# Kernel tuning notes

Measured on AMD Instinct MI355X. Metric: run time of the kernel, lower is better.

Reference implementation:

```python
"""Hybrid decoder block with parallel head groups (Hymba-style integration).

One layer of a pre-norm residual trunk:
  h   = RMSNorm(x)
  u   = h @ W_in  (single combined projection, columns partitioned between mixers)
  A   : gated short convolution (LFM2 style)  y_A = B * conv3(C * v)
  B   : Griffin recurrent block   y_B = RG-LRU(conv4(x_r)) * gelu(g)
  x   = x + concat[RMSNorm(y_A), RMSNorm(y_B)] @ W_out
  x   = x + relu(RMSNorm(x) @ W1)^2 @ W2
  out = RMSNorm(x)
Input  x: (BATCH, SEQ, D_MODEL) float32.
Output  : (BATCH, SEQ, D_MODEL).
"""
import jax, jax.numpy as jnp
from jax import lax

D_MODEL = 1024
BATCH = 8
SEQ = 4096
DEPTH = 1

HEAD_DIM = 64
CONV_WIDTH = D_MODEL // 2
CONV_K = 3
LRU_WIDTH = D_MODEL
LRU_HEADS = LRU_WIDTH // HEAD_DIM
LRU_CONV_K = 4
LRU_C = 8.0
MIX_WIDTH = CONV_WIDTH + LRU_WIDTH
IN_COLS = 3 * CONV_WIDTH + 2 * LRU_WIDTH
D_FF = 4 * D_MODEL
EPS = 1e-6


def rmsnorm(x, g):
    xf = x.astype(jnp.float32)
    y = xf * lax.rsqrt(jnp.mean(xf * xf, axis=-1, keepdims=True) + EPS)
    return (y * g.astype(jnp.float32)).astype(x.dtype)


def causal_dwconv(x, w):
    k_len = w.shape[0]
    s = x.shape[1]
    xp = jnp.pad(x, ((0, 0), (k_len - 1, 0), (0, 0)))
    y = w[0] * xp[:, 0:s]
    for k in range(1, k_len):
        y = y + w[k] * xp[:, k:k + s]
    return y


def block_diag_linear(x, w, b):
    bt, s, _ = x.shape
    xh = x.reshape(bt, s, LRU_HEADS, HEAD_DIM)
    y = jnp.einsum('bshi,hij->bshj', xh, w).reshape(bt, s, LRU_WIDTH)
    return y + b


def rg_lru(x, w_a, b_a, w_x, b_x, lam):
    r = jax.nn.sigmoid(block_diag_linear(x, w_a, b_a).astype(jnp.float32))
    i = jax.nn.sigmoid(block_diag_linear(x, w_x, b_x).astype(jnp.float32))
    log_a = -LRU_C * r * jax.nn.softplus(-lam.astype(jnp.float32))
    a = jnp.exp(log_a)
    mult = jnp.sqrt(-jnp.expm1(2.0 * log_a))
    bx = mult * (i * x.astype(jnp.float32))

    def combine(lhs, rhs):
        a1, b1 = lhs
        a2, b2 = rhs
        return a1 * a2, a2 * b1 + b2

    _, h = lax.associative_scan(combine, (a, bx), axis=1)
    return h.astype(x.dtype)


def setup_inputs(seed: int = 0) -> dict:
    key = jax.random.key(seed)
    ks = jax.random.split(key, 20)
    L = DEPTH
    nrm = jax.random.normal
    x = nrm(ks[0], (BATCH, SEQ, D_MODEL), jnp.float32)
    norm_mix_g = 1.0 + 0.02 * nrm(ks[1], (L, D_MODEL), jnp.float32)
    w_in = nrm(ks[2], (L, D_MODEL, IN_COLS), jnp.float32) * D_MODEL ** -0.5
    conv_w = nrm(ks[3], (L, CONV_K, CONV_WIDTH), jnp.float32) * CONV_K ** -0.5
    rnn_conv_w = nrm(ks[4], (L, LRU_CONV_K, LRU_WIDTH), jnp.float32) * LRU_CONV_K ** -0.5
    rnn_conv_b = 0.01 * nrm(ks[5], (L, LRU_WIDTH), jnp.float32)
    w_a = nrm(ks[6], (L, LRU_HEADS, HEAD_DIM, HEAD_DIM), jnp.float32) * HEAD_DIM ** -0.5
    b_a = 0.01 * nrm(ks[7], (L, LRU_WIDTH), jnp.float32)
    w_x = nrm(ks[8], (L, LRU_HEADS, HEAD_DIM, HEAD_DIM), jnp.float32) * HEAD_DIM ** -0.5
    b_x = 0.01 * nrm(ks[9], (L, LRU_WIDTH), jnp.float32)
    a_c = jax.random.uniform(ks[10], (L, LRU_WIDTH), jnp.float32, 0.9, 0.999)
    s = a_c ** (1.0 / LRU_C)
    lru_lambda = jnp.log(s) - jnp.log1p(-s)
    g_norm_conv = 1.0 + 0.02 * nrm(ks[11], (L, CONV_WIDTH), jnp.float32)
    g_norm_rnn = 1.0 + 0.02 * nrm(ks[12], (L, LRU_WIDTH), jnp.float32)
    w_out = nrm(ks[13], (L, MIX_WIDTH, D_MODEL), jnp.float32) * MIX_WIDTH ** -0.5
    norm_mlp_g = 1.0 + 0.02 * nrm(ks[14], (L, D_MODEL), jnp.float32)
    w_mlp_in = nrm(ks[15], (L, D_MODEL, D_FF), jnp.float32) * D_MODEL ** -0.5
    w_mlp_out = nrm(ks[16], (L, D_FF, D_MODEL), jnp.float32) * D_FF ** -0.5
    final_norm_g = 1.0 + 0.02 * nrm(ks[17], (D_MODEL,), jnp.float32)
    return {"x": x, "norm_mix_g": norm_mix_g, "w_in": w_in, "conv_w": conv_w,
            "rnn_conv_w": rnn_conv_w, "rnn_conv_b": rnn_conv_b,
            "w_a": w_a, "b_a": b_a, "w_x": w_x, "b_x": b_x,
            "lru_lambda": lru_lambda, "g_norm_conv": g_norm_conv,
            "g_norm_rnn": g_norm_rnn, "w_out": w_out, "norm_mlp_g": norm_mlp_g,
            "w_mlp_in": w_mlp_in, "w_mlp_out": w_mlp_out,
            "final_norm_g": final_norm_g}


def reference(x, norm_mix_g, w_in, conv_w, rnn_conv_w, rnn_conv_b, w_a, b_a,
              w_x, b_x, lru_lambda, g_norm_conv, g_norm_rnn, w_out,
              norm_mlp_g, w_mlp_in, w_mlp_out, final_norm_g):
    split_pts = [CONV_WIDTH, 2 * CONV_WIDTH, 3 * CONV_WIDTH,
                 3 * CONV_WIDTH + LRU_WIDTH]
    for l in range(DEPTH):
        h = rmsnorm(x, norm_mix_g[l])
        u = jnp.einsum('bsd,dc->bsc', h, w_in[l])
        gate_b, gate_c, v, x_r, g = jnp.split(u, split_pts, axis=-1)
        y_conv = gate_b * causal_dwconv(gate_c * v, conv_w[l])
        xr = causal_dwconv(x_r, rnn_conv_w[l]) + rnn_conv_b[l]
        y_rnn = rg_lru(xr, w_a[l], b_a[l], w_x[l], b_x[l], lru_lambda[l])
        y_rnn = y_rnn * jax.nn.gelu(g)
        y = jnp.concatenate([rmsnorm(y_conv, g_norm_conv[l]),
                             rmsnorm(y_rnn, g_norm_rnn[l])], axis=-1)
        x = x + jnp.einsum('bsc,cd->bsd', y, w_out[l])
        h = rmsnorm(x, norm_mlp_g[l])
        z = jnp.square(jax.nn.relu(jnp.einsum('bsd,df->bsf', h, w_mlp_in[l])))
        x = x + jnp.einsum('bsf,fd->bsd', z, w_mlp_out[l])
    return rmsnorm(x, final_norm_g)
```

## Files before the change

kernel.hip:

```cpp
#include <hip/hip_runtime.h>
#include <cstdio>
#include <cstdint>

__device__ __forceinline__ float xsum16(float v) { return v + __builtin_bit_cast(float, __builtin_amdgcn_ds_swizzle(__builtin_bit_cast(int, v), 0x401F)); }
__device__ __forceinline__ float xsum32(float v) { const unsigned u = __builtin_bit_cast(unsigned, v); const auto r = __builtin_amdgcn_permlane32_swap(u, u, false, false);
    return __builtin_bit_cast(float, (unsigned)r[0]) + __builtin_bit_cast(float, (unsigned)r[1]); }
template <int CTRL> __device__ __forceinline__ float dpp0f(float v) { return __builtin_bit_cast(float, __builtin_amdgcn_update_dpp(0, __builtin_bit_cast(int, v), CTRL, 0xf, 0xf, false)); }
__device__ __forceinline__ float wave_sum_all(float v) {
    v += dpp0f<0xB1>(v); v += dpp0f<0x4E>(v); v += dpp0f<0x141>(v); v += dpp0f<0x140>(v);
    return xsum32(xsum16(v));
}
namespace pg8 {
#define PG8_LAS __attribute__((address_space(3)))
typedef unsigned short bf16_t;
typedef short bf16x8 __attribute__((ext_vector_type(8)));
typedef float f32x4 __attribute__((ext_vector_type(4)));
typedef unsigned u32x4 __attribute__((ext_vector_type(4)));
constexpr int BM = 256, BK = 64, HALF = 128, HTB = HALF * BK * 2  , STAGE_BYTES = 8 * HTB, NXCD = 8, WGM = 8;

__host__ __device__ __forceinline__ int lds_byte(int r, int c) { const int st = (r >> 4) * 2 + (c >> 5), rr = r & 15, cc = c & 31, ob = rr * 64 + cc * 2; return st * 1024 + (ob ^ (((ob >> 9) & 1) << 5)); }
__host__ __device__ __forceinline__ void stage_rc(int b, int& R, int& C) { const int st = b / 1024, sb = b % 1024, swz = sb ^ (((sb >> 9) & 1) << 5); R = (st >> 1) * 16 + swz / 64; C = (st & 1) * 32 + (swz % 64) / 2; }
__host__ __device__ __forceinline__ int perm32(int rho) { const int n = rho >> 4, i = rho & 15; return 8 * (i >> 2) + 4 * n + (i & 3); }

struct Unit { int pm, pn; };
struct Gemm { const bf16_t* A; const bf16_t* Bt; int M, N, K; };

struct StaticOrder {
    int nM, nN, nwg, G, c;
    __host__ __device__ void init(int M, int N, int G_, int c_) { nM = M / BM; nN = N / BM; nwg = nM * nN; G = G_; c = c_; }
    __host__ __device__ bool next(int i, Unit& u) const {
        const long L = (long)i * G + c; if (L >= nwg) return false;
        int wgid = (int)L; { const int q = nwg / NXCD, r = nwg % NXCD, xcd = wgid % NXCD, off = wgid / NXCD; wgid = (xcd < r ? xcd * (q + 1) : r * (q + 1) + (xcd - r) * q) + off; }
        const int nig = WGM * nN, gid = wgid / nig, fm = gid * WGM, gsz = (nM - fm) < WGM ? (nM - fm) : WGM;
        u.pm = fm + ((wgid % nig) % gsz); u.pn = (wgid % nig) / gsz; return true;
    }
    __device__ __forceinline__ void a_ready(const Unit&) const {}
    __device__ __forceinline__ void done(const Unit&) const {}
};

__device__ __forceinline__ unsigned cvt_pk_bf16(float lo, float hi) { unsigned r; asm volatile("v_cvt_pk_bf16_f32 %0, %1, %2" : "=v"(r) : "v"(lo), "v"(hi)); return r; }
typedef float f32x2 __attribute__((ext_vector_type(2)));
typedef unsigned u32x2 __attribute__((ext_vector_type(2)));
struct EpiStoreBf16 {
    static constexpr bool PERM = true, AFTER_DRAIN = false;
    bf16_t* O; int ldc;
    __device__ __forceinline__ void operator()(const f32x4 (&acc)[2][2][4][2], const Unit& u, int wr, int wc, int fr, int fq) const {
        const int row0 = u.pm * BM + wr * 64 + fr; const int col0 = u.pn * BM + wc * 32 + 8 * fq;
#pragma unroll
        for (int ai = 0; ai < 2; ++ai)
#pragma unroll
            for (int m = 0; m < 4; ++m) { bf16_t* rowp = O + (size_t)(row0 + ai * HALF + m * 16) * ldc + col0;
#pragma unroll
                for (int bj = 0; bj < 2; ++bj) { const f32x4 v0 = acc[ai][bj][m][0], v1 = acc[ai][bj][m][1];
                    u32x4 w; w.x = cvt_pk_bf16(v0[0], v0[1]); w.y = cvt_pk_bf16(v0[2], v0[3]); w.z = cvt_pk_bf16(v1[0], v1[1]); w.w = cvt_pk_bf16(v1[2], v1[3]);
                    *(u32x4*)(rowp + bj * HALF) = w; } }
    }
};
struct EpiRelu2 {
    static constexpr bool PERM = true, AFTER_DRAIN = false;
    bf16_t* O; int ldc; const float* ss; float inv_n, eps;
    __device__ __forceinline__ void operator()(const f32x4 (&acc)[2][2][4][2], const Unit& u, int wr, int wc, int fr, int fq) const {
        const int row0 = u.pm * BM + wr * 64 + fr; const int col0 = u.pn * BM + wc * 32 + 8 * fq;
#pragma unroll
        for (int ai = 0; ai < 2; ++ai)
#pragma unroll
            for (int m = 0; m < 4; ++m) { const int row = row0 + ai * HALF + m * 16;
                const f32x4 p = *(const f32x4*)(ss + (size_t)row * 16 + 4 * fq);
                float s = (p[0] + p[1]) + (p[2] + p[3]); s = xsum32(xsum16(s));
                const float rstd = 1.0f / sqrtf(s * inv_n + eps);
                bf16_t* rowp = O + (size_t)row * ldc + col0;
#pragma unroll
                for (int bj = 0; bj < 2; ++bj) { f32x4 v0 = acc[ai][bj][m][0] * rstd, v1 = acc[ai][bj][m][1] * rstd;
#pragma unroll
                    for (int e = 0; e < 4; ++e) { const float a0 = fmaxf(v0[e], 0.f), a1 = fmaxf(v1[e], 0.f); v0[e] = a0 * a0; v1[e] = a1 * a1; }
                    u32x4 w; w.x = cvt_pk_bf16(v0[0], v0[1]); w.y = cvt_pk_bf16(v0[2], v0[3]); w.z = cvt_pk_bf16(v1[0], v1[1]); w.w = cvt_pk_bf16(v1[2], v1[3]);
                    *(u32x4*)(rowp + bj * HALF) = w; } }
    }
};
struct EpiResid {
    static constexpr bool PERM = false, AFTER_DRAIN = false;
    const float* base; float* out; bf16_t* xb; const f32x2* rs; float* ss; int ldc;
    __device__ __forceinline__ void rescale(f32x4 (&acc)[2][2][4][2], const Unit& u, int wr, int fr) const {
#pragma unroll
        for (int ai = 0; ai < 2; ++ai)
#pragma unroll
            for (int m = 0; m < 4; ++m) { const int row = u.pm * BM + ai * HALF + wr * 64 + m * 16 + fr; const float f = rs[row].x;
#pragma unroll
                for (int bj = 0; bj < 2; ++bj)
#pragma unroll
                    for (int n = 0; n < 2; ++n) acc[ai][bj][m][n] = acc[ai][bj][m][n] * f; }
    }
    __device__ __forceinline__ void operator()(const f32x4 (&acc)[2][2][4][2], const Unit& u, int wr, int wc, int fr, int fq) const {
        const int col0 = u.pn * BM + wc * 32 + 4 * fq;
#pragma unroll
        for (int ai = 0; ai < 2; ++ai)
#pragma unroll
            for (int m = 0; m < 4; ++m) { const int row = u.pm * BM + ai * HALF + wr * 64 + m * 16 + fr; const size_t off = (size_t)row * ldc + col0;
                const float sc = rs ? rs[row].y : 1.0f; float q = 0.f;
#pragma unroll
                for (int bj = 0; bj < 2; ++bj)
#pragma unroll
                    for (int n = 0; n < 2; ++n) { const f32x4 bs = *(const f32x4*)(base + off + bj * HALF + n * 16); const f32x4 o = bs + acc[ai][bj][m][n] * sc;
                        *(f32x4*)(out + off + bj * HALF + n * 16) = o; q += (o[0] * o[0] + o[1] * o[1]) + (o[2] * o[2] + o[3] * o[3]);
                        if (xb) { u32x2 w; w.x = cvt_pk_bf16(o[0], o[1]); w.y = cvt_pk_bf16(o[2], o[3]); *(u32x2*)(xb + off + bj * HALF + n * 16) = w; } }
                q = xsum32(xsum16(q));
                if (fq == 0) ss[(size_t)row * 16 + 4 * u.pn + wc] = q;
                if (m & 1) asm volatile("" ::: "memory"); }
    }
};
template <class Epi, class Sched, bool ALIGN_EPI = false, bool SP2 = false, int RST = -1>
__device__ __forceinline__ void gemm_phase(PG8_LAS unsigned char* lds, const Gemm g, const Sched& S, const Epi& E) {
    int tid_ = __builtin_amdgcn_readfirstlane(threadIdx.x >> 6) * 64 + (int)__lane_id(); asm volatile("" : "+v"(tid_));
    const int tid = tid_, wid = __builtin_amdgcn_readfirstlane(tid >> 6), lane = tid & 63, wr = wid >> 2, wc = wid & 3, fr = lane & 15, fq = lane >> 4;
    const int K = g.K, nt = K / BK;
    unsigned voffA[2], voffB[2];
#pragma unroll
    for (int i = 0; i < 2; ++i) { int R, C; stage_rc(tid * 16 + i * 8192, R, C); const int Rb = Epi::PERM ? ((R & ~31) + perm32(R & 31)) : R;
        voffA[i] = (unsigned)(R * K + C) * 2u; voffB[i] = (unsigned)(Rb * K + C) * 2u; }
    const size_t kstep = (size_t)(BK * 2);
    const size_t hstep = (size_t)HALF * K * 2;
    const size_t tstep = 2 * hstep;
    const unsigned ldsw = (unsigned)wid * 1024u;
    const int aoff = lds_byte(wr * 64 + fr, fq * 8), boff = lds_byte(wc * 32 + fr, fq * 8);
#define PG8_SA(b, h) (((b) * 2 + (h)) * HTB)
#define PG8_SB(b, h) ((4 + (b) * 2 + (h)) * HTB)
#define PG8_STAGE(bufoff, gbase, voff) do { _Pragma("unroll") for (int _i = 0; _i < 2; ++_i) \
        __builtin_amdgcn_global_load_lds((const unsigned*)((const char*)(gbase) + (voff)[_i]), (PG8_LAS unsigned*)(lds + (bufoff) + ldsw + _i * 8192), 16, 0, 0); } while (0)
#define PG8_LDA(dst, b, h) do { _Pragma("unroll") for (int m = 0; m < 4; ++m) _Pragma("unroll") for (int k = 0; k < 2; ++k) dst[m][k] = *(const PG8_LAS bf16x8*)(lds + PG8_SA(b, h) + aoff + m * 2048 + k * 1024); } while (0)
#define PG8_LDB(dst, b, h) do { _Pragma("unroll") for (int n = 0; n < 2; ++n) _Pragma("unroll") for (int k = 0; k < 2; ++k) dst[n][k] = *(const PG8_LAS bf16x8*)(lds + PG8_SB(b, h) + boff + n * 2048 + k * 1024); } while (0)
#define PG8_MMA(ai, bj, At, Bt) do { __builtin_amdgcn_s_setprio(1); _Pragma("unroll") for (int m = 0; m < 4; ++m) _Pragma("unroll") for (int n = 0; n < 2; ++n) _Pragma("unroll") for (int k = 0; k < 2; ++k) \
        acc[ai][bj][m][n] = __builtin_amdgcn_mfma_f32_16x16x32_bf16(Bt[n][k], At[m][k], acc[ai][bj][m][n], 0, 0, 0); __builtin_amdgcn_s_setprio(0); } while (0)
#define PG8_WAIT_V(n) asm volatile("s_waitcnt vmcnt(" #n ")" ::: "memory")
#define PG8_WAIT_L(n) asm volatile("s_waitcnt lgkmcnt(" #n ")" ::: "memory")
#define PG8_BAR __builtin_amdgcn_s_barrier()
#define PG8_SCHED __builtin_amdgcn_sched_barrier(0)
    Unit cur, nxt; int ui = 0;
    if (!S.next(0, cur)) return;
    f32x4 acc[2][2][4][2];
#pragma unroll
    for (int a = 0; a < 2; ++a)
#pragma unroll
        for (int b = 0; b < 2; ++b)
#pragma unroll
            for (int m = 0; m < 4; ++m)
#pragma unroll
                for (int n = 0; n < 2; ++n) acc[a][b][m][n] = (f32x4){0.f, 0.f, 0.f, 0.f};
    bf16x8 At[4][2], B0[2][2], B1[2][2];
    const char* cA = (const char*)g.A + (size_t)cur.pm * tstep; const char* cB = (const char*)g.Bt + (size_t)cur.pn * tstep;
    S.a_ready(cur);
    if constexpr (SP2) {
        PG8_STAGE(PG8_SB(0, 0), cB, voffB); PG8_STAGE(PG8_SB(0, 1), cB + hstep, voffB); PG8_STAGE(PG8_SA(0, 0), cA, voffA); PG8_STAGE(PG8_SA(0, 1), cA + hstep, voffA);
        if (wr == 1) PG8_BAR;
        PG8_WAIT_V(2); PG8_BAR;
        PG8_STAGE(PG8_SB(1, 0), cB + kstep, voffB); PG8_STAGE(PG8_SA(1, 0), cA + kstep, voffA); PG8_STAGE(PG8_SB(1, 1), cB + hstep + kstep, voffB);
        PG8_WAIT_V(6); PG8_BAR;
    } else {
        PG8_STAGE(PG8_SB(0, 0), cB, voffB); PG8_STAGE(PG8_SA(0, 0), cA, voffA); PG8_STAGE(PG8_SB(0, 1), cB + hstep, voffB); PG8_STAGE(PG8_SA(0, 1), cA + hstep, voffA);
        if (wr == 1) PG8_BAR;
        PG8_WAIT_V(4); PG8_BAR;
        PG8_STAGE(PG8_SB(1, 0), cB + kstep, voffB); PG8_STAGE(PG8_SA(1, 0), cA + kstep, voffA); PG8_STAGE(PG8_SB(1, 1), cB + hstep + kstep, voffB);
        PG8_WAIT_V(6); PG8_BAR;
    }
    for (;;) {
        const bool has_next = S.next(ui + 1, nxt);
        const char* nA = has_next ? (const char*)g.A + (size_t)nxt.pm * tstep : cA; const char* nB = has_next ? (const char*)g.Bt + (size_t)nxt.pn * tstep : cB;
        for (int t = 0; t < nt; t += 2) {
            const bool last = (t == nt - 2);
            if constexpr (RST >= 0) { if (t == RST) E.rescale(acc, cur, wr, fr); }
            const char* a1 = cA + (size_t)(t + 1) * kstep;
            const char* a2 = last ? nA : cA + (size_t)(t + 2) * kstep; const char* b2 = last ? nB : cB + (size_t)(t + 2) * kstep;
            const char* a3 = a2 + kstep; const char* b3 = b2 + kstep;
            if (last && has_next) S.a_ready(nxt);
            if constexpr (SP2) {
            PG8_LDB(B0, 0, 0); PG8_LDB(B1, 0, 1); PG8_SCHED; PG8_LDA(At, 0, 0); PG8_STAGE(PG8_SA(1, 1), a1 + hstep, voffA);
            PG8_WAIT_V(8); PG8_WAIT_L(0); PG8_BAR; PG8_MMA(0, 0, At, B0); PG8_MMA(0, 1, At, B1); PG8_BAR; PG8_SCHED;
            PG8_LDA(At, 0, 1); PG8_STAGE(PG8_SB(0, 0), b2, voffB); PG8_STAGE(PG8_SB(0, 1), b2 + hstep, voffB); PG8_STAGE(PG8_SA(0, 0), a2, voffA);
            PG8_WAIT_V(8); PG8_WAIT_L(0); PG8_BAR; PG8_MMA(1, 0, At, B0); PG8_MMA(1, 1, At, B1); PG8_BAR; PG8_SCHED;
            PG8_LDB(B0, 1, 0); PG8_LDB(B1, 1, 1); PG8_SCHED; PG8_LDA(At, 1, 0); PG8_STAGE(PG8_SA(0, 1), a2 + hstep, voffA);
            PG8_WAIT_V(8); PG8_WAIT_L(0); PG8_BAR; PG8_MMA(0, 0, At, B0); PG8_MMA(0, 1, At, B1); PG8_BAR; PG8_SCHED;
            PG8_LDA(At, 1, 1); PG8_STAGE(PG8_SB(1, 0), b3, voffB); PG8_STAGE(PG8_SB(1, 1), b3 + hstep, voffB); PG8_STAGE(PG8_SA(1, 0), a3, voffA);
            PG8_WAIT_V(8); PG8_WAIT_L(0); PG8_BAR; PG8_MMA(1, 0, At, B0); PG8_MMA(1, 1, At, B1); PG8_BAR; PG8_SCHED;
            } else {
            PG8_LDB(B0, 0, 0); PG8_SCHED; PG8_LDA(At, 0, 0); PG8_STAGE(PG8_SA(1, 1), a1 + hstep, voffA);
            PG8_WAIT_L(8); PG8_BAR; PG8_WAIT_L(0); PG8_MMA(0, 0, At, B0); PG8_BAR; PG8_SCHED;
            PG8_LDB(B1, 0, 1); PG8_STAGE(PG8_SB(0, 0), b2, voffB);
            PG8_BAR; PG8_WAIT_L(0); PG8_MMA(0, 1, At, B1); PG8_BAR;
            PG8_LDA(At, 0, 1); PG8_STAGE(PG8_SA(0, 0), a2, voffA);
            PG8_BAR; PG8_WAIT_L(0); PG8_MMA(1, 0, At, B0); PG8_BAR; PG8_SCHED;
            PG8_STAGE(PG8_SB(0, 1), b2 + hstep, voffB);
            PG8_WAIT_V(6); PG8_BAR; PG8_MMA(1, 1, At, B1); PG8_BAR;
            PG8_LDB(B0, 1, 0); PG8_SCHED; PG8_LDA(At, 1, 0); PG8_STAGE(PG8_SA(0, 1), a2 + hstep, voffA);
            PG8_WAIT_L(8); PG8_BAR; PG8_WAIT_L(0); PG8_MMA(0, 0, At, B0); PG8_BAR; PG8_SCHED;
            PG8_LDB(B1, 1, 1); PG8_STAGE(PG8_SB(1, 0), b3, voffB);
            PG8_BAR; PG8_WAIT_L(0); PG8_MMA(0, 1, At, B1); PG8_BAR;
            PG8_LDA(At, 1, 1); PG8_STAGE(PG8_SA(1, 0), a3, voffA);
            PG8_BAR; PG8_WAIT_L(0); PG8_MMA(1, 0, At, B0); PG8_BAR; PG8_SCHED;
            PG8_STAGE(PG8_SB(1, 1), b3 + hstep, voffB);
            PG8_WAIT_V(6); PG8_BAR; PG8_MMA(1, 1, At, B1); PG8_BAR;
            }
        }
        if constexpr (ALIGN_EPI) { if (wr == 0) PG8_BAR; }
        if constexpr (!Epi::AFTER_DRAIN) { E(acc, cur, wr, wc, fr, fq); S.done(cur); }
        if (!has_next) break;
#pragma unroll
        for (int a = 0; a < 2; ++a)
#pragma unroll
            for (int b = 0; b < 2; ++b)
#pragma unroll
                for (int m = 0; m < 4; ++m)
#pragma unroll
                    for (int n = 0; n < 2; ++n) acc[a][b][m][n] = (f32x4){0.f, 0.f, 0.f, 0.f};
        cur = nxt; cA = nA; cB = nB; ++ui;
        if constexpr (ALIGN_EPI) { if (wr == 1) PG8_BAR; }
    }
    PG8_WAIT_V(0);
    if constexpr (!ALIGN_EPI) { if (wr == 0) PG8_BAR; }
    PG8_BAR;
    if constexpr (Epi::AFTER_DRAIN) { E.fused(acc, cur, wr, wc, fr, fq, lds, wid, lane); S.done(cur); }
#undef PG8_SA
#undef PG8_SB
#undef PG8_STAGE
#undef PG8_LDA
#undef PG8_LDB
#undef PG8_MMA
#undef PG8_WAIT_V
#undef PG8_WAIT_L
#undef PG8_BAR
#undef PG8_SCHED
}
}
constexpr int NWAVES = 8;
constexpr int BATCH = 8, SEQ = 4096, D = 1024, CW = 512, LW = 1024, MIXW = CW + LW, INC = 3 * CW + 2 * LW, FF = 4096, NH = 16;
constexpr int M = BATCH * SEQ;
constexpr int COL_GB = 0, COL_GC = CW, COL_V = 2 * CW, COL_XR = 3 * CW, COL_G = 3 * CW + LW;
constexpr float EPS = 1e-6f;
constexpr int TCH = 128, NCHUNK = SEQ / TCH;
constexpr size_t MiB = 1u << 20;
constexpr int CW_BAR = 4096; constexpr size_t CTL_ZERO_BYTES = 64 * 1024;
constexpr size_t WS_WIN = 2 * MiB, WS_WOUT = 10 * MiB, WS_W1 = 14 * MiB, WS_W2 = 22 * MiB;
constexpr size_t WS_WF = 30 * MiB;
constexpr size_t WS_NSP = 30 * MiB + 512 * 1024;
constexpr size_t WS_SUMA = 31 * MiB, WS_SUMH = 32 * MiB;
constexpr size_t WS_RS = 33 * MiB;
constexpr size_t WS_SS1 = 34 * MiB, WS_SS2 = 36 * MiB;
constexpr size_t WS_XN = 40 * MiB;
constexpr size_t WS_U = 104 * MiB;
constexpr size_t WS_Y = 328 * MiB;
constexpr size_t WS_Z = 104 * MiB;
constexpr size_t WS_END = 424 * MiB;
static_assert(WS_XN + (size_t)M * D * 2 <= WS_U && WS_U + (size_t)M * INC * 2 <= WS_Y && WS_Y + (size_t)M * MIXW * 2 <= WS_END && WS_Z + (size_t)M * FF * 2 <= WS_END, "d_ws map");
static_assert(WS_WIN + (size_t)INC * D * 2 <= WS_WOUT && WS_WOUT + (size_t)D * MIXW * 2 <= WS_W1 && WS_W1 + (size_t)FF * D * 2 <= WS_W2 && WS_W2 + (size_t)FF * D * 2 <= WS_WF, "weights map");
constexpr int RING_BYTES = 131072;
constexpr int LDS_BYTES = 147456;
constexpr int L_RCW = 0, L_RCB = 16384, L_BA = 20480, L_BX = 24576, L_NSP = 28672, L_CW = 32768, L_SSA = 38912, L_SSB = 43008, L_MIX_END = 51200;

#define LAS __attribute__((address_space(3)))
typedef unsigned short bf16;
// ... 154 lines not shown
                const unsigned gw_ = gwd[i >> 1];
                const float g = (i & 1) ? bf_hi(gw_) : bf_lo(gw_);
                const float u3 = 1.5957691216f * (g + 0.044715f * g * g * g);
                const float yv = bv * (g * sigm(u3));
                yv4[j] = yv; q2 = fmaf(yv, yv, q2);
            }
        }
        if (PASS == 1) { yo[2 * n] = pk2(yv4[0], yv4[1]); yo[2 * n + 1] = pk2(yv4[2], yv4[3]); }
    }
    if (PASS == 1) {
        v4u* dst = (v4u*)yrow; dst[0] = (v4u){yo[0], yo[1], yo[2], yo[3]}; dst[1] = (v4u){yo[4], yo[5], yo[6], yo[7]};
        q2 = xsum32(xsum16(q2));
        if (fq == 0) ((LAS float*)(lds + L_SSB))[tok * 16 + h] = q2;
    }
}

__device__ __forceinline__ void conv_tile(LAS unsigned char* lds, const v4u (&gc)[2], const v4u (&vv)[2], const v4u (&gb)[2], float (&pp)[16], bf16* yrow, int ca0, int fr, int fq, int tok, int wave) {
    const unsigned cwd[8] = {gc[0].x, gc[0].y, gc[0].z, gc[0].w, gc[1].x, gc[1].y, gc[1].z, gc[1].w};
    const unsigned vwd[8] = {vv[0].x, vv[0].y, vv[0].z, vv[0].w, vv[1].x, vv[1].y, vv[1].z, vv[1].w};
    const unsigned bwd[8] = {gb[0].x, gb[0].y, gb[0].z, gb[0].w, gb[1].x, gb[1].y, gb[1].z, gb[1].w};
    unsigned yo[8]; float q2 = 0.f;
#pragma unroll
    for (int q = 0; q < 4; ++q) {
        const f32x4 w0 = *(const LAS f32x4*)(lds + L_CW + (0 * CW + ca0 + 4 * q) * 4), w1 = *(const LAS f32x4*)(lds + L_CW + (1 * CW + ca0 + 4 * q) * 4), w2 = *(const LAS f32x4*)(lds + L_CW + (2 * CW + ca0 + 4 * q) * 4);
        float y4[4];
#pragma unroll
        for (int e = 0; e < 4; ++e) { const int i = 4 * q + e; const unsigned cwd_ = cwd[i >> 1], vwd_ = vwd[i >> 1], bwd_ = bwd[i >> 1];
            const float p = (i & 1) ? bf_hi(cwd_) * bf_hi(vwd_) : bf_lo(cwd_) * bf_lo(vwd_);
            const float s1 = SHIFT_F(1, p, pp[i]), s2 = SHIFT_F(2, p, pp[i]);
            pp[i] = p;
            const float yv = ((i & 1) ? bf_hi(bwd_) : bf_lo(bwd_)) * fmaf(w2[e], p, fmaf(w1[e], s1, w0[e] * s2));
            y4[e] = yv; q2 = fmaf(yv, yv, q2); }
        yo[2 * q] = pk2(y4[0], y4[1]); yo[2 * q + 1] = pk2(y4[2], y4[3]);
    }
    v4u* dst = (v4u*)yrow; dst[0] = (v4u){yo[0], yo[1], yo[2], yo[3]}; dst[1] = (v4u){yo[4], yo[5], yo[6], yo[7]};
    q2 = xsum32(xsum16(q2));
    if (fq == 0) ((LAS float*)(lds + L_SSA))[tok * 8 + wave] = q2;
}

template <int PASS>
__device__ __forceinline__ void mixer_unit(LAS unsigned char* lds, const MixP& P, int b, int c, int wave, int lane, int tid) {
    const size_t rowbase = (size_t)b * SEQ;
    const size_t row0 = rowbase + (size_t)c * TCH;
    const size_t prow0 = c > 0 ? row0 - 16 : row0;
    constexpr int NT = TCH / 16;
#pragma unroll 1
    for (int hl = 0; hl < 2; ++hl) {
        int lane_w = (int)__lane_id(); asm volatile("" : "+v"(lane_w));
        const int fr = lane_w & 15, fq = lane_w >> 4;
        const int h = wave * 2 + hl, ch0 = 64 * h + 16 * fq;
        const int loffU = fr * INC + 16 * fq, loffY = fr * MIXW + 16 * fq;
        float hc[16], ac[16];
#pragma unroll
        for (int i = 0; i < 16; ++i) { hc[i] = 0.f; ac[i] = 1.f; }
        if (PASS == 1) {
            const bool v0 = fr < c, v1 = (16 + fr) < c;
            const size_t o0 = ((size_t)(b * NCHUNK + (v0 ? fr : 0))) * LW + ch0, o1 = ((size_t)(b * NCHUNK + (v1 ? 16 + fr : 0))) * LW + ch0;
#pragma unroll
            for (int q = 0; q < 4; ++q) {
                const f32x4 a0 = *(const f32x4*)(P.SUMA + o0 + 4 * q), h0 = *(const f32x4*)(P.SUMH + o0 + 4 * q), a1 = *(const f32x4*)(P.SUMA + o1 + 4 * q), h1 = *(const f32x4*)(P.SUMH + o1 + 4 * q);
#pragma unroll
                for (int e = 0; e < 4; ++e) {
                    float a = v0 ? a0[e] : 1.f, hh = v0 ? h0[e] : 0.f, a2 = v1 ? a1[e] : 1.f, h2 = v1 ? h1[e] : 0.f;
                    DPP_COMBINE(0x111, hh, a) DPP_COMBINE(0x112, hh, a) DPP_COMBINE(0x114, hh, a) DPP_COMBINE(0x118, hh, a)
                    DPP_COMBINE(0x111, h2, a2) DPP_COMBINE(0x112, h2, a2) DPP_COMBINE(0x114, h2, a2) DPP_COMBINE(0x118, h2, a2)
                    hc[4 * q + e] = fmaf(a2, hh, h2);
                }
            }
            asm volatile("" ::: "memory");
        }
        bf16x8 WA[4][2], WX[4][2];
#pragma unroll
        for (int n = 0; n < 4; ++n)
#pragma unroll
            for (int s = 0; s < 2; ++s) {
                WA[n][s] = *(const bf16x8*)(P.WF + ((size_t)((((h * 2 + 0) * 4 + n) * 2 + s) * 64 + lane_w)) * 8);
                WX[n][s] = *(const bf16x8*)(P.WF + ((size_t)((((h * 2 + 1) * 4 + n) * 2 + s) * 64 + lane_w)) * 8); }
        v4u xp[2], xc[2], xn[2], gcur[2], gnx[2];
        ld2(xp, P.U + (prow0 * INC + COL_XR + 64 * h) + loffU);
        if (c == 0) { xp[0] = (v4u){0u, 0u, 0u, 0u}; xp[1] = xp[0]; }
        ld2(xc, P.U + (row0 * INC + COL_XR + 64 * h) + loffU);
        gcur[0] = (v4u){0u, 0u, 0u, 0u}; gcur[1] = gcur[0]; gnx[0] = gcur[0]; gnx[1] = gcur[0];
        if (PASS == 1) ld2(gcur, P.U + (row0 * INC + COL_G + 64 * h) + loffU);
#pragma unroll 1
        for (int m = 0; m < NT; ++m) {
            const int mn = (m + 1 < NT) ? m + 1 : m;
            const bf16* nrow = P.U + ((row0 + 16 * mn) * INC + 64 * h);
            ld2(xn, nrow + COL_XR + loffU);
            if (PASS == 1) ld2(gnx, nrow + COL_G + loffU);
            asm volatile("" ::: "memory");
            lru_tile<PASS>(lds, xc, xp, gcur, WA, WX, hc, ac, P.Y + ((row0 + 16 * m) * MIXW + CW + 64 * h) + loffY, ch0, fr, fq, 16 * m + fr, h);
            xp[0] = xc[0]; xp[1] = xc[1]; xc[0] = xn[0]; xc[1] = xn[1]; gcur[0] = gnx[0]; gcur[1] = gnx[1];
        }
        if (PASS == 0) {
            if (fr == 15) { const size_t o = ((size_t)(b * NCHUNK + c)) * LW + ch0;
#pragma unroll
                for (int q = 0; q < 4; ++q) { *(f32x4*)(P.SUMA + o + 4 * q) = (f32x4){ac[4 * q], ac[4 * q + 1], ac[4 * q + 2], ac[4 * q + 3]};
                                              *(f32x4*)(P.SUMH + o + 4 * q) = (f32x4){hc[4 * q], hc[4 * q + 1], hc[4 * q + 2], hc[4 * q + 3]}; } }
        }
    }
    if (PASS == 1) {
        int lane_c = (int)__lane_id(); asm volatile("" : "+v"(lane_c));
        const int fr = lane_c & 15, fq = lane_c >> 4;
        const int ca0 = 64 * wave + 16 * fq;
        const int loffU = fr * INC + 16 * fq, loffY = fr * MIXW + 16 * fq;
        float pp[16];
        { v4u c_[2], v_[2]; ld2(c_, P.U + (prow0 * INC + COL_GC + 64 * wave) + loffU); ld2(v_, P.U + (prow0 * INC + COL_V + 64 * wave) + loffU);
          const unsigned cwd[8] = {c_[0].x, c_[0].y, c_[0].z, c_[0].w, c_[1].x, c_[1].y, c_[1].z, c_[1].w}; const unsigned vwd[8] = {v_[0].x, v_[0].y, v_[0].z, v_[0].w, v_[1].x, v_[1].y, v_[1].z, v_[1].w};
#pragma unroll
          for (int i = 0; i < 16; ++i) { const float p = (i & 1) ? bf_hi(cwd[i >> 1]) * bf_hi(vwd[i >> 1]) : bf_lo(cwd[i >> 1]) * bf_lo(vwd[i >> 1]); pp[i] = (c == 0) ? 0.f : p; } }
        v4u gc[2], vv[2], gb[2], gcn[2], vvn[2], gbn[2];
        { const bf16* r0 = P.U + (row0 * INC + 64 * wave); ld2(gc, r0 + COL_GC + loffU); ld2(vv, r0 + COL_V + loffU); ld2(gb, r0 + COL_GB + loffU); }
#pragma unroll 1
        for (int m = 0; m < NT; ++m) {
            const int mn = (m + 1 < NT) ? m + 1 : m;
            const bf16* nrow = P.U + ((row0 + 16 * mn) * INC + 64 * wave);
            ld2(gcn, nrow + COL_GC + loffU); ld2(vvn, nrow + COL_V + loffU); ld2(gbn, nrow + COL_GB + loffU);
            asm volatile("" ::: "memory");
            conv_tile(lds, gc, vv, gb, pp, P.Y + ((row0 + 16 * m) * MIXW + 64 * wave) + loffY, ca0, fr, fq, 16 * m + fr, wave);
            gc[0] = gcn[0]; gc[1] = gcn[1]; vv[0] = vvn[0]; vv[1] = vvn[1]; gb[0] = gbn[0]; gb[1] = gbn[1];
        }
        __syncthreads();
        tid = wave * 64 + (int)__lane_id(); asm volatile("" : "+v"(tid));
        if (tid < TCH) {
            const LAS float* sa = (const LAS float*)(lds + L_SSA) + tid * 8; const LAS float* sb = (const LAS float*)(lds + L_SSB) + tid * 16;
            float a = 0.f, bsum = 0.f;
#pragma unroll
            for (int i = 0; i < 8; ++i) a += sa[i];
#pragma unroll
            for (int i = 0; i < 16; ++i) bsum += sb[i];
            const float rA = 1.0f / sqrtf(a * (1.0f / CW) + EPS), rB = 1.0f / sqrtf(bsum * (1.0f / LW) + EPS);
            P.RS[row0 + tid] = (f32x2){rA / rB, rB};
        }
        __syncthreads();
    }
}

__global__ void __launch_bounds__(NWAVES * 64, 2) hybrid_fwd(Args args) {
    extern __shared__ __attribute__((aligned(16))) unsigned char lds_raw[];
    LAS unsigned char* lds = (LAS unsigned char*)lds_raw;
    const int wave = __builtin_amdgcn_readfirstlane(threadIdx.x >> 6); const int lane = (int)__lane_id(); const int tid = wave * 64 + lane;
    const int G = gridDim.x; const int bx = blockIdx.x; const int vcu = (G % 8 == 0) ? (bx % 8) * (G / 8) + bx / 8 : bx;
    unsigned char* ws = args.ws;
    const float* x = args.in[I_X]; float* out = args.out;
    bf16* Win_t = (bf16*)(ws + WS_WIN); bf16* Wout_t = (bf16*)(ws + WS_WOUT); bf16* W1_t = (bf16*)(ws + WS_W1); bf16* W2_t = (bf16*)(ws + WS_W2);
    bf16* WF = (bf16*)(ws + WS_WF); float* NSP = (float*)(ws + WS_NSP); float* SUMA = (float*)(ws + WS_SUMA); float* SUMH = (float*)(ws + WS_SUMH);
    f32x2* RS = (f32x2*)(ws + WS_RS); float* SS1 = (float*)(ws + WS_SS1); float* SS2 = (float*)(ws + WS_SS2);
    bf16* XN = (bf16*)(ws + WS_XN); bf16* U = (bf16*)(ws + WS_U); bf16* Y = (bf16*)(ws + WS_Y); bf16* Z = (bf16*)(ws + WS_Z);
    const int gw = vcu * NWAVES + wave, NGW = G * NWAVES;
    for (int u = tid; u < (LDS_BYTES - RING_BYTES) / 4; u += NWAVES * 64) ((LAS unsigned*)(lds + RING_BYTES))[u] = 0u;
    __syncthreads();
    const XcdBarrier bar = xcd_barrier_post((unsigned*)ws + CW_BAR, (volatile LAS unsigned*)(lds + RING_BYTES) + 8);

    {
        LAS float* scr = (LAS float*)(lds + wave * 16384);
        constexpr int I_IN = (D / 64) * (INC / 32), I_OUT = (MIXW / 64) * (D / 32), I_1 = (D / 64) * (FF / 32), I_2 = (FF / 64) * (D / 32);
        constexpr int NITEMS = I_IN + I_OUT + I_1 + I_2;
        for (int it = gw; it < NITEMS; it += NGW) {
            int r = it;
            if (r < I_IN) { p0_transpose_item(args.in[I_WIN], D, INC, Win_t, scr, r, lane, nullptr, nullptr, 0); continue; } r -= I_IN;
            if (r < I_OUT) { p0_transpose_item(args.in[I_WOUT], MIXW, D, Wout_t, scr, r, lane, args.in[I_GCONV], args.in[I_GRNN], CW); continue; } r -= I_OUT;
            if (r < I_1) { p0_transpose_item(args.in[I_W1], D, FF, W1_t, scr, r, lane, args.in[I_GMLP], args.in[I_GMLP], D); continue; } r -= I_1;
            p0_transpose_item(args.in[I_W2], FF, D, W2_t, scr, r, lane, nullptr, nullptr, 0);
        }
        for (int idx = vcu * (NWAVES * 64) + tid; idx < NH * 2 * 4 * 2 * 64; idx += G * NWAVES * 64) {
            const int ln = idx & 63, s = (idx >> 6) & 1, n = (idx >> 7) & 3, gate = (idx >> 9) & 1, h = idx >> 10;
            const int r = ln & 15, fqp = ln >> 4, oc = 16 * (r >> 2) + 4 * n + (r & 3);
            const float* w = (gate ? args.in[I_WX] : args.in[I_WA]) + (size_t)h * 4096 + oc;
            float v[8];
#pragma unroll
            for (int j = 0; j < 8; ++j) v[j] = w[(16 * fqp + 8 * s + j) * 64];
            v4u o; o.x = pk2(v[0], v[1]); o.y = pk2(v[2], v[3]); o.z = pk2(v[4], v[5]); o.w = pk2(v[6], v[7]);
            *(v4u*)(WF + (size_t)idx * 8) = o;
        }
        for (int idx = vcu * (NWAVES * 64) + tid; idx < LW; idx += G * NWAVES * 64) NSP[idx] = -8.0f * log1pf(expf(-args.in[I_LAM][idx]));
        { const float* gm = args.in[I_GMIX]; f32x4 gv[4];
#pragma unroll
          for (int j = 0; j < 4; ++j) gv[j] = *((const f32x4*)gm + lane + 64 * j);
          for (int m = gw; m < M; m += NGW) {
            const f32x4* xr = (const f32x4*)(x + (size_t)m * D) + lane; f32x4 v[4]; float s2 = 0.f;
#pragma unroll
            for (int j = 0; j < 4; ++j) { v[j] = xr[64 * j]; s2 += (v[j].x * v[j].x + v[j].y * v[j].y) + (v[j].z * v[j].z + v[j].w * v[j].w); }
            const float rstd = 1.0f / sqrtf(wave_sum(s2) * (1.0f / D) + EPS);
            unsigned long long* o8 = (unsigned long long*)(XN + (size_t)m * D) + lane;
#pragma unroll
            for (int j = 0; j < 4; ++j) o8[64 * j] = (unsigned long long)pk2(v[j].x * rstd * gv[j].x, v[j].y * rstd * gv[j].y) | ((unsigned long long)pk2(v[j].z * rstd * gv[j].z, v[j].w * rstd * gv[j].w) << 32);
          } }
    }
    xcd_barrier(bar);

    {
        pg8::Gemm g{XN, Win_t, M, INC, D}; pg8::StaticOrder S; S.init(M, INC, G, bx);
        pg8::EpiStoreBf16 E{U, INC};
        pg8::gemm_phase<pg8::EpiStoreBf16, pg8::StaticOrder, true, true>(lds, g, S, E);
    }
    xcd_barrier(bar);

    {
        int tid2 = wave * 64 + (int)__lane_id(); asm volatile("" : "+v"(tid2));
        for (int i = tid2; i < 4 * LW; i += NWAVES * 64) ((LAS float*)(lds + L_RCW))[i] = args.in[I_RCW][i];
        for (int i = tid2; i < LW; i += NWAVES * 64) { ((LAS float*)(lds + L_RCB))[i] = args.in[I_RCB][i]; ((LAS float*)(lds + L_BA))[i] = args.in[I_BA][i]; ((LAS float*)(lds + L_BX))[i] = args.in[I_BX][i]; ((LAS float*)(lds + L_NSP))[i] = NSP[i]; }
        for (int i = tid2; i < 3 * CW; i += NWAVES * 64) ((LAS float*)(lds + L_CW))[i] = args.in[I_CONVW][i];
        __syncthreads();
        const MixP P{U, WF, Y, SUMA, SUMH, RS};
#ifndef REP_MIX
#define REP_MIX 1
#endif
        for (int rep = 0; rep < REP_MIX; ++rep) for (int u = vcu; u < BATCH * NCHUNK; u += G) mixer_unit<0>(lds, P, u / NCHUNK, u % NCHUNK, wave, 0, 0);
        xcd_barrier(bar);
        for (int rep = 0; rep < REP_MIX; ++rep) for (int u = vcu; u < BATCH * NCHUNK; u += G) mixer_unit<1>(lds, P, u / NCHUNK, u % NCHUNK, wave, 0, 0);
    }
    xcd_barrier(bar);

    {
        pg8::Gemm g{Y, Wout_t, M, D, MIXW}; pg8::StaticOrder S; S.init(M, D, G, bx);
        pg8::EpiResid E{x, out, XN, (const pg8::f32x2*)RS, SS1, D};
        pg8::gemm_phase<pg8::EpiResid, pg8::StaticOrder, true, true, CW / 64>(lds, g, S, E);
    }
    xcd_barrier(bar);

    {
        pg8::Gemm g{XN, W1_t, M, FF, D}; pg8::StaticOrder S; S.init(M, FF, G, bx);
        pg8::EpiRelu2 E{Z, FF, SS1, 1.0f / D, EPS};
        pg8::gemm_phase<pg8::EpiRelu2, pg8::StaticOrder, true, true>(lds, g, S, E);
    }
    xcd_barrier(bar);

    {
        pg8::Gemm g{Z, W2_t, M, D, FF}; pg8::StaticOrder S; S.init(M, D, G, bx);
        pg8::EpiResid E{out, out, nullptr, nullptr, SS2, D};
        pg8::gemm_phase<pg8::EpiResid, pg8::StaticOrder, true, true>(lds, g, S, E);
    }
    xcd_barrier(bar);

    {
        int lane6 = (int)__lane_id(); asm volatile("" : "+v"(lane6));
        const float* gf = args.in[I_GFIN]; f32x4 gv[4];
#pragma unroll
        for (int j = 0; j < 4; ++j) gv[j] = *((const f32x4*)gf + lane6 + 64 * j);
        for (int m = gw; m < M; m += NGW) {
            const float p = (lane6 < 16) ? SS2[(size_t)m * 16 + lane6] : 0.f;
            const float rstd = 1.0f / sqrtf(wave_sum(p) * (1.0f / D) + EPS);
            f32x4* xr = (f32x4*)(out + (size_t)m * D) + lane6;
#pragma unroll
            for (int j = 0; j < 4; ++j) { const f32x4 v = xr[64 * j]; xr[64 * j] = v * rstd * gv[j]; }
        }
    }
}

extern "C" void kernel_launch(void* const* d_in, const int* in_sizes, int n_in, void* d_out, int out_size, void* d_ws, size_t ws_size, hipStream_t stream) {
    static int grid = 0;
    if (grid == 0) {
        if (n_in != 18 || in_sizes[0] != M * D || out_size != M * D || ws_size < WS_END) { fprintf(stderr, "kernel_launch: unexpected shapes (n_in %d, in0 %d, out %d, ws %zu); nothing launched\n", n_in, n_in > 0 ? in_sizes[0] : -1, out_size, ws_size); grid = -1; return; }
        int dev = 0, cus = 0, per_cu = 0;
        if (hipGetDevice(&dev) != hipSuccess || hipDeviceGetAttribute(&cus, hipDeviceAttributeMultiprocessorCount, dev) != hipSuccess) { grid = -1; return; }
        if (hipFuncSetAttribute((const void*)hybrid_fwd, hipFuncAttributeMaxDynamicSharedMemorySize, LDS_BYTES) != hipSuccess) { fprintf(stderr, "kernel_launch: hipFuncSetAttribute failed\n"); grid = -1; return; }
        if (hipOccupancyMaxActiveBlocksPerMultiprocessor(&per_cu, (const void*)hybrid_fwd, NWAVES * 64, LDS_BYTES) != hipSuccess || per_cu < 1) { fprintf(stderr, "kernel_launch: occupancy query says %d blocks per CU\n", per_cu); (void)hipGetLastError(); grid = -1; return; }
        grid = cus;
    }
    if (grid < 0) return;
    Args a{};
    for (int i = 0; i < 18; ++i) a.in[i] = (const float*)d_in[i];
    a.out = (float*)d_out; a.ws = (unsigned char*)d_ws;
    void* kargs[] = {&a};
    if (hipMemsetAsync(d_ws, 0, CTL_ZERO_BYTES, stream) != hipSuccess) { fprintf(stderr, "kernel_launch: hipMemsetAsync failed\n"); return; }
    const hipError_t e = hipLaunchCooperativeKernel((const void*)hybrid_fwd, dim3(grid), dim3(NWAVES * 64), kargs, LDS_BYTES, stream);
    if (e != hipSuccess) fprintf(stderr, "kernel_launch: cooperative launch failed: %s (grid %d)\n", hipGetErrorString(e), grid);
}
```

Baseline: 1.163 ms.

## Keep residual stream in bf16 between GEMM epilogues instead of fp32 out buffer

The mixer output projection epilogue now writes the residual sum only as bf16 into XN, with PERM layout and 8-wide column grouping, and drops the fp32 write to out. The MLP down-projection epilogue reads the bf16 residual from XN, adds to it, and writes it back in place. The final RMSNorm then reads that bf16 value and expands it to fp32 output. The RMSNorm passes are also restructured to load four rows per wave before reducing. This removes fp32 residual read/write traffic, but rounding the residual to bf16 loses precision in the trunk.

After: 1.102 ms. 1.05x faster.

```diff
diff --git a/kernel.hip b/kernel.hip
--- a/kernel.hip
+++ b/kernel.hip
@@ -77,9 +77,9 @@
                     *(u32x4*)(rowp + bj * HALF) = w; } }
     }
 };
-struct EpiResid {
-    static constexpr bool PERM = false, AFTER_DRAIN = false;
-    const float* base; float* out; bf16_t* xb; const f32x2* rs; float* ss; int ldc;
+struct EpiMix {
+    static constexpr bool PERM = true, AFTER_DRAIN = false;
+    const float* base; bf16_t* xb; const f32x2* rs; float* ss; int ldc;
     __device__ __forceinline__ void rescale(f32x4 (&acc)[2][2][4][2], const Unit& u, int wr, int fr) const {
 #pragma unroll
         for (int ai = 0; ai < 2; ++ai)
@@ -91,18 +91,40 @@
                     for (int n = 0; n < 2; ++n) acc[ai][bj][m][n] = acc[ai][bj][m][n] * f; }
     }
     __device__ __forceinline__ void operator()(const f32x4 (&acc)[2][2][4][2], const Unit& u, int wr, int wc, int fr, int fq) const {
-        const int col0 = u.pn * BM + wc * 32 + 4 * fq;
+        const int col0 = u.pn * BM + wc * 32 + 8 * fq;
 #pragma unroll
         for (int ai = 0; ai < 2; ++ai)
 #pragma unroll
             for (int m = 0; m < 4; ++m) { const int row = u.pm * BM + ai * HALF + wr * 64 + m * 16 + fr; const size_t off = (size_t)row * ldc + col0;
-                const float sc = rs ? rs[row].y : 1.0f; float q = 0.f;
-#pragma unroll
-                for (int bj = 0; bj < 2; ++bj)
-#pragma unroll
-                    for (int n = 0; n < 2; ++n) { const f32x4 bs = *(const f32x4*)(base + off + bj * HALF + n * 16); const f32x4 o = bs + acc[ai][bj][m][n] * sc;
-                        *(f32x4*)(out + off + bj * HALF + n * 16) = o; q += (o[0] * o[0] + o[1] * o[1]) + (o[2] * o[2] + o[3] * o[3]);
-                        if (xb) { u32x2 w; w.x = cvt_pk_bf16(o[0], o[1]); w.y = cvt_pk_bf16(o[2], o[3]); *(u32x2*)(xb + off + bj * HALF + n * 16) = w; } }
+                const float sc = rs[row].y; float q = 0.f;
+#pragma unroll
+                for (int bj = 0; bj < 2; ++bj) { const f32x4 b0 = *(const f32x4*)(base + off + bj * HALF), b1 = *(const f32x4*)(base + off + bj * HALF + 4);
+                    const f32x4 o0 = b0 + acc[ai][bj][m][0] * sc, o1 = b1 + acc[ai][bj][m][1] * sc;
+                    q += ((o0[0] * o0[0] + o0[1] * o0[1]) + (o0[2] * o0[2] + o0[3] * o0[3])) + ((o1[0] * o1[0] + o1[1] * o1[1]) + (o1[2] * o1[2] + o1[3] * o1[3]));
+                    u32x4 w; w.x = cvt_pk_bf16(o0[0], o0[1]); w.y = cvt_pk_bf16(o0[2], o0[3]); w.z = cvt_pk_bf16(o1[0], o1[1]); w.w = cvt_pk_bf16(o1[2], o1[3]);
+                    *(u32x4*)(xb + off + bj * HALF) = w; }
+                q = xsum32(xsum16(q));
+                if (fq == 0) ss[(size_t)row * 16 + 4 * u.pn + wc] = q;
+                if (m & 1) asm volatile("" ::: "memory"); }
+    }
+};
+struct EpiMlp {
+    static constexpr bool PERM = true, AFTER_DRAIN = false;
+    bf16_t* xb; float* ss; int ldc;
+    __device__ __forceinline__ void operator()(const f32x4 (&acc)[2][2][4][2], const Unit& u, int wr, int wc, int fr, int fq) const {
+        const int col0 = u.pn * BM + wc * 32 + 8 * fq;
+#pragma unroll
+        for (int ai = 0; ai < 2; ++ai)
+#pragma unroll
+            for (int m = 0; m < 4; ++m) { const int row = u.pm * BM + ai * HALF + wr * 64 + m * 16 + fr; const size_t off = (size_t)row * ldc + col0; float q = 0.f;
+#pragma unroll
+                for (int bj = 0; bj < 2; ++bj) { const u32x4 b = *(const u32x4*)(xb + off + bj * HALF);
+                    const f32x4 b0 = (f32x4){__builtin_bit_cast(float, b.x << 16), __builtin_bit_cast(float, b.x & 0xffff0000u), __builtin_bit_cast(float, b.y << 16), __builtin_bit_cast(float, b.y & 0xffff0000u)};
+                    const f32x4 b1 = (f32x4){__builtin_bit_cast(float, b.z << 16), __builtin_bit_cast(float, b.z & 0xffff0000u), __builtin_bit_cast(float, b.w << 16), __builtin_bit_cast(float, b.w & 0xffff0000u)};
+                    const f32x4 o0 = b0 + acc[ai][bj][m][0], o1 = b1 + acc[ai][bj][m][1];
+                    q += ((o0[0] * o0[0] + o0[1] * o0[1]) + (o0[2] * o0[2] + o0[3] * o0[3])) + ((o1[0] * o1[0] + o1[1] * o1[1]) + (o1[2] * o1[2] + o1[3] * o1[3]));
+                    u32x4 w; w.x = cvt_pk_bf16(o0[0], o0[1]); w.y = cvt_pk_bf16(o0[2], o0[3]); w.z = cvt_pk_bf16(o1[0], o1[1]); w.w = cvt_pk_bf16(o1[2], o1[3]);
+                    *(u32x4*)(xb + off + bj * HALF) = w; }
                 q = xsum32(xsum16(q));
                 if (fq == 0) ss[(size_t)row * 16 + 4 * u.pn + wc] = q;
                 if (m & 1) asm volatile("" ::: "memory"); }
@@ -563,7 +585,10 @@
     __syncthreads();
     const XcdBarrier bar = xcd_barrier_post((unsigned*)ws + CW_BAR, (volatile LAS unsigned*)(lds + RING_BYTES) + 8);
 
-    {
+#ifndef REP_P0
+#define REP_P0 1
+#endif
+    for (int rep0 = 0; rep0 < REP_P0; ++rep0) {
         LAS float* scr = (LAS float*)(lds + wave * 16384);
         constexpr int I_IN = (D / 64) * (INC / 32), I_OUT = (MIXW / 64) * (D / 32), I_1 = (D / 64) * (FF / 32), I_2 = (FF / 64) * (D / 32);
         constexpr int NITEMS = I_IN + I_OUT + I_1 + I_2;
@@ -588,14 +613,20 @@
         { const float* gm = args.in[I_GMIX]; f32x4 gv[4];
 #pragma unroll
           for (int j = 0; j < 4; ++j) gv[j] = *((const f32x4*)gm + lane + 64 * j);
-          for (int m = gw; m < M; m += NGW) {
-            const f32x4* xr = (const f32x4*)(x + (size_t)m * D) + lane; f32x4 v[4]; float s2 = 0.f;
-#pragma unroll
-            for (int j = 0; j < 4; ++j) { v[j] = xr[64 * j]; s2 += (v[j].x * v[j].x + v[j].y * v[j].y) + (v[j].z * v[j].z + v[j].w * v[j].w); }
-            const float rstd = 1.0f / sqrtf(wave_sum(s2) * (1.0f / D) + EPS);
-            unsigned long long* o8 = (unsigned long long*)(XN + (size_t)m * D) + lane;
-#pragma unroll
-            for (int j = 0; j < 4; ++j) o8[64 * j] = (unsigned long long)pk2(v[j].x * rstd * gv[j].x, v[j].y * rstd * gv[j].y) | ((unsigned long long)pk2(v[j].z * rstd * gv[j].z, v[j].w * rstd * gv[j].w) << 32);
+          for (int m0 = gw * 4; m0 < M; m0 += NGW * 4) {
+            f32x4 v[4][4];
+#pragma unroll
+            for (int r = 0; r < 4; ++r) { const f32x4* xr = (const f32x4*)(x + (size_t)(m0 + r) * D) + lane;
+#pragma unroll
+                for (int j = 0; j < 4; ++j) v[r][j] = xr[64 * j]; }
+#pragma unroll
+            for (int r = 0; r < 4; ++r) { float s2 = 0.f;
+#pragma unroll
+                for (int j = 0; j < 4; ++j) s2 += (v[r][j].x * v[r][j].x + v[r][j].y * v[r][j].y) + (v[r][j].z * v[r][j].z + v[r][j].w * v[r][j].w);
+                const float rstd = 1.0f / sqrtf(wave_sum(s2) * (1.0f / D) + EPS);
+                unsigned long long* o8 = (unsigned long long*)(XN + (size_t)(m0 + r) * D) + lane;
+#pragma unroll
+                for (int j = 0; j < 4; ++j) o8[64 * j] = (unsigned long long)pk2(v[r][j].x * rstd * gv[j].x, v[r][j].y * rstd * gv[j].y) | ((unsigned long long)pk2(v[r][j].z * rstd * gv[j].z, v[r][j].w * rstd * gv[j].w) << 32); }
           } }
     }
     xcd_barrier(bar);
@@ -625,8 +656,8 @@
 
     {
         pg8::Gemm g{Y, Wout_t, M, D, MIXW}; pg8::StaticOrder S; S.init(M, D, G, bx);
-        pg8::EpiResid E{x, out, XN, (const pg8::f32x2*)RS, SS1, D};
-        pg8::gemm_phase<pg8::EpiResid, pg8::StaticOrder, true, true, CW / 64>(lds, g, S, E);
+        pg8::EpiMix E{x, XN, (const pg8::f32x2*)RS, SS1, D};
+        pg8::gemm_phase<pg8::EpiMix, pg8::StaticOrder, true, true, CW / 64>(lds, g, S, E);
     }
     xcd_barrier(bar);
 
@@ -639,8 +670,8 @@
 
     {
         pg8::Gemm g{Z, W2_t, M, D, FF}; pg8::StaticOrder S; S.init(M, D, G, bx);
-        pg8::EpiResid E{out, out, nullptr, nullptr, SS2, D};
-        pg8::gemm_phase<pg8::EpiResid, pg8::StaticOrder, true, true>(lds, g, S, E);
+        pg8::EpiMlp E{XN, SS2, D};
+        pg8::gemm_phase<pg8::EpiMlp, pg8::StaticOrder, true, true>(lds, g, S, E);
     }
     xcd_barrier(bar);
 
@@ -648,13 +679,19 @@
         int lane6 = (int)__lane_id(); asm volatile("" : "+v"(lane6));
         const float* gf = args.in[I_GFIN]; f32x4 gv[4];
 #pragma unroll
-        for (int j = 0; j < 4; ++j) gv[j] = *((const f32x4*)gf + lane6 + 64 * j);
-        for (int m = gw; m < M; m += NGW) {
-            const float p = (lane6 < 16) ? SS2[(size_t)m * 16 + lane6] : 0.f;
-            const float rstd = 1.0f / sqrtf(wave_sum(p) * (1.0f / D) + EPS);
-            f32x4* xr = (f32x4*)(out + (size_t)m * D) + lane6;
-#pragma unroll
-            for (int j = 0; j < 4; ++j) { const f32x4 v = xr[64 * j]; xr[64 * j] = v * rstd * gv[j]; }
+        for (int j = 0; j < 4; ++j) gv[j] = *((const f32x4*)gf + 4 * lane6 + j);
+        for (int m0 = gw * 4; m0 < M; m0 += NGW * 4) {
+            v4u xv[4][2]; float p[4];
+#pragma unroll
+            for (int r = 0; r < 4; ++r) { const v4u* s = (const v4u*)(XN + (size_t)(m0 + r) * D) + 2 * lane6; xv[r][0] = s[0]; xv[r][1] = s[1]; p[r] = (lane6 < 16) ? SS2[(size_t)(m0 + r) * 16 + lane6] : 0.f; }
+#pragma unroll
+            for (int r = 0; r < 4; ++r) {
+                const float rstd = 1.0f / sqrtf(wave_sum(p[r]) * (1.0f / D) + EPS);
+                f32x4* o = (f32x4*)(out + (size_t)(m0 + r) * D) + 4 * lane6;
+                const unsigned w[8] = {xv[r][0].x, xv[r][0].y, xv[r][0].z, xv[r][0].w, xv[r][1].x, xv[r][1].y, xv[r][1].z, xv[r][1].w};
+#pragma unroll
+                for (int j = 0; j < 4; ++j) o[j] = (f32x4){bf_lo(w[2 * j]), bf_hi(w[2 * j]), bf_lo(w[2 * j + 1]), bf_hi(w[2 * j + 1])} * rstd * gv[j];
+            }
         }
     }
 }
```
